# Optimization experiments

Hardware: AMD Instinct MI355X
Metric: run time of the kernel (lower is better)

The kernel has to match this reference:

```python
import jax
import jax.numpy as jnp
from jax import lax
import numpy as np

D_MODEL = 1024
BATCH = 32
SEQ = 2048
DEPTH = 4

GRID_W = 64
N_MIXERS = 3
HEAD_DIM = 64
D_FF = 4 * D_MODEL
D_PLE = 256
NA_HEADS = D_MODEL // HEAD_DIM
NA_KH_MAX = 8
NA_KW = 16
GQA_HEADS = D_MODEL // HEAD_DIM
GQA_KV_HEADS = GQA_HEADS // 4
GQA_GROUP = GQA_HEADS // GQA_KV_HEADS
Q_BLOCK = 128
ROPE_THETA = 10000.0
ML_HEADS = 8
ML_DV = D_MODEL // ML_HEADS
ML_DQK = ML_DV // 2
ML_CHUNK = 64
N_A = (DEPTH + N_MIXERS - 1) // N_MIXERS
N_B = (DEPTH + N_MIXERS - 2) // N_MIXERS
N_C = DEPTH // N_MIXERS
DN_ALPHA = (2 * DEPTH) ** 0.25
DN_BETA = (8 * DEPTH) ** -0.25
EPS = 1e-6


def layer_norm(x, g, b):
    xf = x.astype(jnp.float32)
    mu = jnp.mean(xf, -1, keepdims=True)
    var = jnp.mean(jnp.square(xf - mu), -1, keepdims=True)
    return ((xf - mu) * lax.rsqrt(var + EPS) * g.astype(jnp.float32) + b.astype(jnp.float32)).astype(x.dtype)


def rms_norm(x, g):
    xf = x.astype(jnp.float32)
    return xf * lax.rsqrt(jnp.mean(jnp.square(xf), -1, keepdims=True) + EPS) * g.astype(jnp.float32)


def neighborhood_attention(x, w_qkv, rpb, w_o):
    bsz, seq, _ = x.shape
    rows = seq // GRID_W
    kh = min(NA_KH_MAX, rows)
    qkv = (x @ w_qkv).reshape(bsz, rows, GRID_W, 3, NA_HEADS, HEAD_DIM)
    q = qkv[:, :, :, 0] * HEAD_DIM ** -0.5
    k = qkv[:, :, :, 1]
    v = qkv[:, :, :, 2]
    col = np.arange(GRID_W)
    c0 = np.clip(col - NA_KW // 2, 0, GRID_W - NA_KW)
    col_in = (col[None, :] >= c0[:, None]) & (col[None, :] < c0[:, None] + NA_KW)
    dc = np.clip(col[None, :] - col[:, None], 1 - NA_KW, NA_KW - 1) + NA_KW - 1

    def row_block(r):
        r0 = jnp.clip(r - kh // 2, 0, rows - kh)
        q_r = lax.dynamic_index_in_dim(q, r, axis=1, keepdims=False)
        k_b = lax.dynamic_slice_in_dim(k, r0, kh, axis=1)
        v_b = lax.dynamic_slice_in_dim(v, r0, kh, axis=1)
        s = jnp.einsum('bqhd,bakhd->bhqak', q_r, k_b, preferred_element_type=jnp.float32)
        dr = r0 + jnp.arange(kh) - r + NA_KH_MAX - 1
        bias = rpb[:, dr[None, :, None], dc[:, None, :]].astype(jnp.float32)
        s = jnp.where(col_in[:, None, :], s + bias, -jnp.inf)
        pr = jax.nn.softmax(s, axis=(-2, -1))
        return jnp.einsum('bhqak,bakhd->bqhd', pr.astype(v.dtype), v_b)

    out = lax.map(row_block, jnp.arange(rows))
    return jnp.moveaxis(out, 0, 1).reshape(bsz, seq, D_MODEL) @ w_o


def axial_rope_tables(seq):
    t = jnp.arange(seq)
    row = (t // GRID_W).astype(jnp.float32)
    col = (t % GRID_W).astype(jnp.float32)
    n_pairs = HEAD_DIM // 4
    inv = ROPE_THETA ** (-jnp.arange(n_pairs, dtype=jnp.float32) / n_pairs)
    ang = jnp.concatenate([row[:, None] * inv, col[:, None] * inv], -1)
    return jnp.cos(ang), jnp.sin(ang)


def apply_rope(x, cos, sin):
    shape = (x.shape[1],) + (1,) * (x.ndim - 3) + (cos.shape[-1],)
    c = cos.reshape(shape)
    s = sin.reshape(shape)
    x0, x1 = x[..., 0::2], x[..., 1::2]
    return jnp.stack([x0 * c - x1 * s, x0 * s + x1 * c], -1).reshape(x.shape)


def gqa_axial(x, w_qkv, q_norm, k_norm, w_o):
    bsz, seq, _ = x.shape
    kvd = GQA_KV_HEADS * HEAD_DIM
    qkv = x @ w_qkv
    q = qkv[..., :D_MODEL].reshape(bsz, seq, GQA_KV_HEADS, GQA_GROUP, HEAD_DIM)
    k = qkv[..., D_MODEL:D_MODEL + kvd].reshape(bsz, seq, GQA_KV_HEADS, HEAD_DIM)
    v = qkv[..., D_MODEL + kvd:].reshape(bsz, seq, GQA_KV_HEADS, HEAD_DIM)
    cos, sin = axial_rope_tables(seq)
    q = (apply_rope(rms_norm(q, q_norm), cos, sin) * HEAD_DIM ** -0.5).astype(x.dtype)
    k = apply_rope(rms_norm(k, k_norm), cos, sin).astype(x.dtype)
    n_blk = seq // Q_BLOCK
    qb = jnp.moveaxis(q.reshape(bsz, n_blk, Q_BLOCK, GQA_KV_HEADS, GQA_GROUP, HEAD_DIM), 1, 0)

    def block(q_blk):
        s = jnp.einsum('bqkgd,bskd->bkgqs', q_blk, k, preferred_element_type=jnp.float32)
        pr = jax.nn.softmax(s, axis=-1)
        return jnp.einsum('bkgqs,bskd->bqkgd', pr.astype(v.dtype), v)

    out = lax.map(block, qb)
    return jnp.moveaxis(out, 0, 1).reshape(bsz, seq, D_MODEL) @ w_o


def mlstm_scan(q, k, v, log_i, log_f):
    bsz, nh, seq, dqk = q.shape
    dv = v.shape[-1]
    nc, L = seq // ML_CHUNK, ML_CHUNK
    qc, kc, vc = [jnp.moveaxis(a.reshape(bsz, nh, nc, L, a.shape[-1]), 2, 0) for a in (q, k, v)]
    ic, fc = [jnp.moveaxis(a.reshape(bsz, nh, nc, L), 2, 0) for a in (log_i, log_f)]
    tri = jnp.tril(jnp.ones((L, L), bool))

    def step(carry, xs):
        C, n, m = carry
        q_, k_, v_, li, lf = xs
        b = jnp.cumsum(lf, axis=-1)
        d = jnp.where(tri, b[..., :, None] - b[..., None, :] + li[..., None, :], -jnp.inf)
        inter = b + m[..., None]
        m_t = jnp.maximum(jnp.max(d, -1), inter)
        w = jnp.exp(d - m_t[..., None])
        s_inter = jnp.exp(inter - m_t)
        qk = jnp.einsum('bhtd,bhsd->bhts', q_, k_) * w
        num = s_inter[..., None] * jnp.einsum('bhtd,bhdv->bhtv', q_, C) + jnp.einsum('bhts,bhsv->bhtv', qk, v_)
        den = s_inter * jnp.einsum('bhtd,bhd->bht', q_, n) + jnp.sum(qk, -1)
        h = num / jnp.maximum(jnp.abs(den), jnp.exp(-m_t))[..., None]
        b_last = b[..., -1]
        g = b_last[..., None] - b + li
        m_new = jnp.maximum(b_last + m, jnp.max(g, -1))
        decay = jnp.exp(b_last + m - m_new)
        wk = jnp.exp(g - m_new[..., None])[..., None] * k_
        C_new = decay[..., None, None] * C + jnp.einsum('bhsd,bhsv->bhdv', wk, v_)
        n_new = decay[..., None] * n + jnp.sum(wk, -2)
        return (C_new, n_new, m_new), h

    init = (jnp.zeros((bsz, nh, dqk, dv), jnp.float32), jnp.zeros((bsz, nh, dqk), jnp.float32),
            jnp.zeros((bsz, nh), jnp.float32))
    _, h = lax.scan(step, init, (qc, kc, vc, ic, fc))
    return jnp.moveaxis(h, 0, 2).reshape(bsz, nh, seq, dv)


def mlstm_mixer(x, w_in, b_gates, norm_g, w_o):
    bsz, seq, _ = x.shape
    qk_w = ML_HEADS * ML_DQK
    z = x @ w_in

    def heads(a, dh):
        return a.reshape(bsz, seq, ML_HEADS, dh).transpose(0, 2, 1, 3).astype(jnp.float32)

    q = heads(z[..., :qk_w], ML_DQK) * ML_DQK ** -0.5
    k = heads(z[..., qk_w:2 * qk_w], ML_DQK)
    v = heads(z[..., 2 * qk_w:2 * qk_w + D_MODEL], ML_DV)
    o = jax.nn.sigmoid(z[..., 2 * qk_w + D_MODEL:2 * qk_w + 2 * D_MODEL].astype(jnp.float32))
    gates = (z[..., 2 * qk_w + 2 * D_MODEL:].astype(jnp.float32) + b_gates.astype(jnp.float32))
    gates = gates.reshape(bsz, seq, 4, ML_HEADS).transpose(2, 0, 3, 1)
    i_fw, f_fw, i_bw, f_bw = gates[0], gates[1], gates[2], gates[3]
    h_fw = mlstm_scan(q, k, v, i_fw, jax.nn.log_sigmoid(f_fw))
    flip = lambda a: jnp.flip(a, axis=2)
    h_bw = flip(mlstm_scan(flip(q), flip(k), flip(v), flip(i_bw), flip(jax.nn.log_sigmoid(f_bw))))
    h = (h_fw + h_bw).transpose(0, 2, 1, 3)
    h = rms_norm(h, norm_g.reshape(ML_HEADS, ML_DV)).reshape(bsz, seq, D_MODEL)
    return (o * h).astype(x.dtype) @ w_o


def setup_inputs(seed: int = 0) -> dict:
    key = jax.random.key(seed)
    ks = jax.random.split(key, 24)
    f32 = jnp.float32

    def dense(k, shape, scale=1.0):
        return jax.random.normal(k, shape, f32) * (shape[-2] ** -0.5) * scale

    def gain(k, shape):
        return 1.0 + 0.02 * jax.random.normal(k, shape, f32)

    def small(k, shape):
        return 0.02 * jax.random.normal(k, shape, f32)

    x = jax.random.normal(ks[0], (BATCH, SEQ, D_MODEL), f32)
    p = jax.random.normal(ks[1], (DEPTH, BATCH, SEQ, D_PLE), f32)
    na_scale = jnp.concatenate([jnp.ones((2 * D_MODEL,), f32), jnp.full((D_MODEL,), DN_BETA, f32)])
    na_w_qkv = dense(ks[2], (N_A, D_MODEL, 3 * D_MODEL)) * na_scale
    na_rpb = small(ks[3], (N_A, NA_HEADS, 2 * NA_KH_MAX - 1, 2 * NA_KW - 1))
    na_w_o = dense(ks[4], (N_A, D_MODEL, D_MODEL), DN_BETA)
    kvd = GQA_KV_HEADS * HEAD_DIM
    gq_scale = jnp.concatenate([jnp.ones((D_MODEL + kvd,), f32), jnp.full((kvd,), DN_BETA, f32)])
    gq_w_qkv = dense(ks[5], (N_B, D_MODEL, D_MODEL + 2 * kvd)) * gq_scale
    gq_q_norm = gain(ks[6], (N_B, HEAD_DIM))
    gq_k_norm = gain(ks[7], (N_B, HEAD_DIM))
    gq_w_o = dense(ks[8], (N_B, D_MODEL, D_MODEL), DN_BETA)
    ml_cols = 2 * ML_HEADS * ML_DQK + 2 * D_MODEL + 4 * ML_HEADS
    ml_w_in = dense(ks[9], (N_C, D_MODEL, ml_cols))
    f_bias = jnp.linspace(3.0, 6.0, ML_HEADS, dtype=f32)
    zero_b = jnp.zeros((ML_HEADS,), f32)
    ml_b_gates = (0.1 * jax.random.normal(ks[10], (N_C, 4, ML_HEADS), f32)
                  + jnp.stack([zero_b, f_bias, zero_b, f_bias])).reshape(N_C, 4 * ML_HEADS)
    ml_norm_g = gain(ks[11], (N_C, D_MODEL))
    ml_w_o = dense(ks[12], (N_C, D_MODEL, D_MODEL), DN_BETA)
    ln1_g = gain(ks[13], (DEPTH, D_MODEL))
    ln1_b = small(ks[14], (DEPTH, D_MODEL))
    w_ff1 = dense(ks[15], (DEPTH, D_MODEL, D_FF))
    w_ff2 = dense(ks[16], (DEPTH, D_FF, D_MODEL), DN_BETA)
    ln2_g = gain(ks[17], (DEPTH, D_MODEL))
    ln2_b = small(ks[18], (DEPTH, D_MODEL))
    w_ple_gate = dense(ks[19], (DEPTH, D_MODEL, D_MODEL))
    w_ple_proj = dense(ks[20], (DEPTH, D_PLE, D_MODEL), DN_BETA)
    return {'x': x, 'p': p, 'na_w_qkv': na_w_qkv, 'na_rpb': na_rpb, 'na_w_o': na_w_o,
            'gq_w_qkv': gq_w_qkv, 'gq_q_norm': gq_q_norm, 'gq_k_norm': gq_k_norm, 'gq_w_o': gq_w_o,
            'ml_w_in': ml_w_in, 'ml_b_gates': ml_b_gates, 'ml_norm_g': ml_norm_g, 'ml_w_o': ml_w_o,
            'ln1_g': ln1_g, 'ln1_b': ln1_b, 'w_ff1': w_ff1, 'w_ff2': w_ff2, 'ln2_g': ln2_g, 'ln2_b': ln2_b,
            'w_ple_gate': w_ple_gate, 'w_ple_proj': w_ple_proj}


def reference(x, p, na_w_qkv, na_rpb, na_w_o, gq_w_qkv, gq_q_norm, gq_k_norm, gq_w_o,
              ml_w_in, ml_b_gates, ml_norm_g, ml_w_o, ln1_g, ln1_b, w_ff1, w_ff2, ln2_g, ln2_b,
              w_ple_gate, w_ple_proj):
    for i in range(DEPTH):
        kind, j = i % N_MIXERS, i // N_MIXERS
        if kind == 0:
            mix = neighborhood_attention(x, na_w_qkv[j], na_rpb[j], na_w_o[j])
        elif kind == 1:
            mix = gqa_axial(x, gq_w_qkv[j], gq_q_norm[j], gq_k_norm[j], gq_w_o[j])
        else:
            mix = mlstm_mixer(x, ml_w_in[j], ml_b_gates[j], ml_norm_g[j], ml_w_o[j])
        x = layer_norm(DN_ALPHA * x + mix, ln1_g[i], ln1_b[i])
        hid = jnp.square(jax.nn.relu(x @ w_ff1[i]))
        ple = jax.nn.sigmoid(x @ w_ple_gate[i]) * (p[i] @ w_ple_proj[i])
        x = layer_norm(DN_ALPHA * x + hid @ w_ff2[i] + ple, ln2_g[i], ln2_b[i])
    return x
```

## Files before the change

### kernel.hip

```cpp
#include <hip/hip_runtime.h>
#include <hip/hip_cooperative_groups.h>
#include <cstdio>
#include <cstdint>
namespace cg = cooperative_groups;
namespace pg8 {
#define PG8_LAS __attribute__((address_space(3)))
typedef unsigned short bf16_t;
typedef short bf16x8 __attribute__((ext_vector_type(8)));
typedef float f32x4 __attribute__((ext_vector_type(4)));
typedef unsigned u32x4 __attribute__((ext_vector_type(4)));
constexpr int BM = 256, BK = 64, HALF = 128, HTB = HALF * BK * 2  , STAGE_BYTES = 8 * HTB, NXCD = 8, WGM = 8;

__host__ __device__ __forceinline__ int lds_byte(int r, int c) { const int st = (r >> 4) * 2 + (c >> 5), rr = r & 15, cc = c & 31, ob = rr * 64 + cc * 2; return st * 1024 + (ob ^ (((ob >> 9) & 1) << 5)); }
__host__ __device__ __forceinline__ void stage_rc(int b, int& R, int& C) { const int st = b / 1024, sb = b % 1024, swz = sb ^ (((sb >> 9) & 1) << 5); R = (st >> 1) * 16 + swz / 64; C = (st & 1) * 32 + (swz % 64) / 2; }
__host__ __device__ __forceinline__ int perm32(int rho) { const int n = rho >> 4, i = rho & 15; return 8 * (i >> 2) + 4 * n + (i & 3); }

struct Unit { int pm, pn; };
struct Gemm { const bf16_t* A; const bf16_t* Bt; int M, N, K; };

struct StaticOrder {
    int nM, nN, nwg, G, c;
    __host__ __device__ void init(int M, int N, int G_, int c_) { nM = M / BM; nN = N / BM; nwg = nM * nN; G = G_; c = c_; }
    __host__ __device__ bool next(int i, Unit& u) const {
        const long L = (long)i * G + c; if (L >= nwg) return false;
// ... 8 lines not shown
__device__ __forceinline__ unsigned cvt_pk_bf16(float lo, float hi) { unsigned r; asm volatile("v_cvt_pk_bf16_f32 %0, %1, %2" : "=v"(r) : "v"(lo), "v"(hi)); return r; }
typedef float f32x2 __attribute__((ext_vector_type(2)));
__device__ __forceinline__ float bf2f(unsigned short h) { return __uint_as_float(((unsigned)h) << 16); }
__device__ __forceinline__ float sigmoidf_(float x) { return 1.0f / (1.0f + __expf(-x)); }
struct EpiPlain {
    static constexpr bool PERM = true, AFTER_DRAIN = false;
    bf16_t* O; int ldc; int scale_cols; float scale;
    __device__ __forceinline__ void operator()(const f32x4 (&acc)[2][2][4][2], const Unit& u, int wr, int wc, int fr, int fq) const {
        const int row0 = u.pm * BM + wr * 64 + fr, col0 = u.pn * BM + wc * 32 + 8 * fq;
        const float sc = (u.pn * BM < scale_cols) ? scale : 1.f;
#pragma unroll
        for (int ai = 0; ai < 2; ++ai)
#pragma unroll
            for (int m = 0; m < 4; ++m) { bf16_t* rowp = O + (size_t)(row0 + ai * HALF + m * 16) * ldc + col0;
#pragma unroll
                for (int bj = 0; bj < 2; ++bj) { f32x4 v0 = acc[ai][bj][m][0] * sc, v1 = acc[ai][bj][m][1] * sc;
                    u32x4 w; w.x = cvt_pk_bf16(v0[0], v0[1]); w.y = cvt_pk_bf16(v0[2], v0[3]); w.z = cvt_pk_bf16(v1[0], v1[1]); w.w = cvt_pk_bf16(v1[2], v1[3]);
                    *(u32x4*)(rowp + bj * HALF) = w; } }
    }
};
struct EpiMl {
    static constexpr bool PERM = true, AFTER_DRAIN = false;
    bf16_t* O; float* gates; const float* bias;
    __device__ __forceinline__ void operator()(const f32x4 (&acc)[2][2][4][2], const Unit& u, int wr, int wc, int fr, int fq) const {
        const int row0 = u.pm * BM + wr * 64 + fr;
        if (u.pn < 12) {
            const int col0 = u.pn * BM + wc * 32 + 8 * fq; const float sc = (u.pn < 2) ? 0.125f : 1.f;
#pragma unroll
            for (int ai = 0; ai < 2; ++ai)
#pragma unroll
                for (int m = 0; m < 4; ++m) { bf16_t* rowp = O + (size_t)(row0 + ai * HALF + m * 16) * 3072 + col0;
#pragma unroll
                    for (int bj = 0; bj < 2; ++bj) { f32x4 v0 = acc[ai][bj][m][0] * sc, v1 = acc[ai][bj][m][1] * sc;
                        u32x4 w; w.x = cvt_pk_bf16(v0[0], v0[1]); w.y = cvt_pk_bf16(v0[2], v0[3]); w.z = cvt_pk_bf16(v1[0], v1[1]); w.w = cvt_pk_bf16(v1[2], v1[3]);
                        *(u32x4*)(rowp + bj * HALF) = w; } }
        } else if (wc == 0) {
            const f32x4 b0 = *(const f32x4*)(bias + 8 * fq), b1 = *(const f32x4*)(bias + 8 * fq + 4);
#pragma unroll
            for (int ai = 0; ai < 2; ++ai)
#pragma unroll
                for (int m = 0; m < 4; ++m) { float* gp = gates + (size_t)(row0 + ai * HALF + m * 16) * 32 + 8 * fq;
                    *(f32x4*)gp = acc[ai][0][m][0] + b0; *(f32x4*)(gp + 4) = acc[ai][0][m][1] + b1; }
        }
    }
};
struct EpiFf1 {
    static constexpr bool PERM = true, AFTER_DRAIN = false;
    bf16_t* H; bf16_t* PP;
    __device__ __forceinline__ void operator()(const f32x4 (&acc)[2][2][4][2], const Unit& u, int wr, int wc, int fr, int fq) const {
        const int row0 = u.pm * BM + wr * 64 + fr;
        if (u.pn < 16) {
            const int col0 = u.pn * BM + wc * 32 + 8 * fq;
#pragma unroll
            for (int ai = 0; ai < 2; ++ai)
#pragma unroll
                for (int m = 0; m < 4; ++m) { bf16_t* rowp = H + (size_t)(row0 + ai * HALF + m * 16) * 4096 + col0;
#pragma unroll
                    for (int bj = 0; bj < 2; ++bj) { f32x4 v0 = acc[ai][bj][m][0], v1 = acc[ai][bj][m][1];
#pragma unroll
                        for (int e = 0; e < 4; ++e) { const float a = fmaxf(v0[e], 0.f), b = fmaxf(v1[e], 0.f); v0[e] = a * a; v1[e] = b * b; }
                        u32x4 w; w.x = cvt_pk_bf16(v0[0], v0[1]); w.y = cvt_pk_bf16(v0[2], v0[3]); w.z = cvt_pk_bf16(v1[0], v1[1]); w.w = cvt_pk_bf16(v1[2], v1[3]);
                        *(u32x4*)(rowp + bj * HALF) = w; } }
        } else {
            const int col0 = (u.pn - 16) * BM + wc * 32 + 8 * fq;
#pragma unroll
            for (int ai = 0; ai < 2; ++ai)
#pragma unroll
                for (int m = 0; m < 4; ++m) { bf16_t* rowp = PP + (size_t)(row0 + ai * HALF + m * 16) * 1024 + col0;
#pragma unroll
                    for (int bj = 0; bj < 2; ++bj) { f32x4 v0 = acc[ai][bj][m][0], v1 = acc[ai][bj][m][1];
                        const u32x4 pp = *(const u32x4*)(rowp + bj * HALF);
                        const unsigned pw[4] = {pp.x, pp.y, pp.z, pp.w};
#pragma unroll
                        for (int e = 0; e < 2; ++e) {
                            v0[2 * e]     = sigmoidf_(v0[2 * e])     * __uint_as_float(pw[e] << 16);
                            v0[2 * e + 1] = sigmoidf_(v0[2 * e + 1]) * __uint_as_float(pw[e] & 0xffff0000u);
                            v1[2 * e]     = sigmoidf_(v1[2 * e])     * __uint_as_float(pw[2 + e] << 16);
                            v1[2 * e + 1] = sigmoidf_(v1[2 * e + 1]) * __uint_as_float(pw[2 + e] & 0xffff0000u); }
                        u32x4 w; w.x = cvt_pk_bf16(v0[0], v0[1]); w.y = cvt_pk_bf16(v0[2], v0[3]); w.z = cvt_pk_bf16(v1[0], v1[1]); w.w = cvt_pk_bf16(v1[2], v1[3]);
                        *(u32x4*)(rowp + bj * HALF) = w; } }
        }
    }
};
struct EpiResid {
    static constexpr bool PERM = false, AFTER_DRAIN = false;
    const float* res; float* out; const bf16_t* ple; float alpha;
    __device__ __forceinline__ void operator()(const f32x4 (&acc)[2][2][4][2], const Unit& u, int wr, int wc, int fr, int fq) const {
        const int row0 = u.pm * BM + wr * 64 + fr, col0 = u.pn * BM + wc * 32 + 4 * fq;
#pragma unroll
        for (int ai = 0; ai < 2; ++ai)
#pragma unroll
            for (int m = 0; m < 4; ++m) { const size_t off = (size_t)(row0 + ai * HALF + m * 16) * 1024 + col0;
#pragma unroll
                for (int bj = 0; bj < 2; ++bj)
#pragma unroll
                    for (int n = 0; n < 2; ++n) { const size_t o2 = off + bj * HALF + n * 16;
                        const f32x4 r = *(const f32x4*)(res + o2); f32x4 v = acc[ai][bj][m][n] + r * alpha;
                        if (ple) { const unsigned long long pw = *(const unsigned long long*)(ple + o2); const unsigned lo = (unsigned)pw, hi = (unsigned)(pw >> 32);
                            v[0] += __uint_as_float(lo << 16); v[1] += __uint_as_float(lo & 0xffff0000u); v[2] += __uint_as_float(hi << 16); v[3] += __uint_as_float(hi & 0xffff0000u); }
                        *(f32x4*)(out + o2) = v; } }
    }
};
template <class Epi, class Sched, bool ALIGN_EPI = false, bool SP2 = false>
__device__ __forceinline__ void gemm_phase(PG8_LAS unsigned char* lds, const Gemm g, const Sched& S, const Epi& E) {
    const int tid = threadIdx.x, wid = __builtin_amdgcn_readfirstlane(tid >> 6), lane = tid & 63, wr = wid >> 2, wc = wid & 3, fr = lane & 15, fq = lane >> 4;
    const int K = g.K, nt = K / BK;
    unsigned voffA[2], voffB[2];
#pragma unroll
    for (int i = 0; i < 2; ++i) { int R, C; stage_rc(tid * 16 + i * 8192, R, C); const int Rb = Epi::PERM ? ((R & ~31) + perm32(R & 31)) : R;
        voffA[i] = (unsigned)(R * K + C) * 2u; voffB[i] = (unsigned)(Rb * K + C) * 2u; }
    const size_t kstep = (size_t)(BK * 2);
    const size_t hstep = (size_t)HALF * K * 2;
    const size_t tstep = 2 * hstep;
    const unsigned ldsw = (unsigned)wid * 1024u;
    const int aoff = lds_byte(wr * 64 + fr, fq * 8), boff = lds_byte(wc * 32 + fr, fq * 8);
#define PG8_SA(b, h) (((b) * 2 + (h)) * HTB)
#define PG8_SB(b, h) ((4 + (b) * 2 + (h)) * HTB)
#define PG8_STAGE(bufoff, gbase, voff) do { _Pragma("unroll") for (int _i = 0; _i < 2; ++_i) \
        __builtin_amdgcn_global_load_lds((const unsigned*)((const char*)(gbase) + (voff)[_i]), (PG8_LAS unsigned*)(lds + (bufoff) + ldsw + _i * 8192), 16, 0, 0); } while (0)
#define PG8_LDA(dst, b, h) do { _Pragma("unroll") for (int m = 0; m < 4; ++m) _Pragma("unroll") for (int k = 0; k < 2; ++k) dst[m][k] = *(const PG8_LAS bf16x8*)(lds + PG8_SA(b, h) + aoff + m * 2048 + k * 1024); } while (0)
#define PG8_LDB(dst, b, h) do { _Pragma("unroll") for (int n = 0; n < 2; ++n) _Pragma("unroll") for (int k = 0; k < 2; ++k) dst[n][k] = *(const PG8_LAS bf16x8*)(lds + PG8_SB(b, h) + boff + n * 2048 + k * 1024); } while (0)
#define PG8_MMA(ai, bj, At, Bt) do { __builtin_amdgcn_s_setprio(1); _Pragma("unroll") for (int m = 0; m < 4; ++m) _Pragma("unroll") for (int n = 0; n < 2; ++n) _Pragma("unroll") for (int k = 0; k < 2; ++k) \
        acc[ai][bj][m][n] = __builtin_amdgcn_mfma_f32_16x16x32_bf16(Bt[n][k], At[m][k], acc[ai][bj][m][n], 0, 0, 0); __builtin_amdgcn_s_setprio(0); } while (0)
#define PG8_WAIT_V(n) asm volatile("s_waitcnt vmcnt(" #n ")" ::: "memory")
#define PG8_WAIT_L(n) asm volatile("s_waitcnt lgkmcnt(" #n ")" ::: "memory")
#define PG8_BAR __builtin_amdgcn_s_barrier()
#define PG8_SCHED __builtin_amdgcn_sched_barrier(0)
    Unit cur, nxt; int ui = 0;
    if (!S.next(0, cur)) return;
    f32x4 acc[2][2][4][2];
#pragma unroll
    for (int a = 0; a < 2; ++a)
#pragma unroll
        for (int b = 0; b < 2; ++b)
#pragma unroll
            for (int m = 0; m < 4; ++m)
#pragma unroll
                for (int n = 0; n < 2; ++n) acc[a][b][m][n] = (f32x4){0.f, 0.f, 0.f, 0.f};
    bf16x8 At[4][2], B0[2][2], B1[2][2];
    const char* cA = (const char*)g.A + (size_t)cur.pm * tstep; const char* cB = (const char*)g.Bt + (size_t)cur.pn * tstep;
    S.a_ready(cur);
    if constexpr (SP2) {
        PG8_STAGE(PG8_SB(0, 0), cB, voffB); PG8_STAGE(PG8_SB(0, 1), cB + hstep, voffB); PG8_STAGE(PG8_SA(0, 0), cA, voffA); PG8_STAGE(PG8_SA(0, 1), cA + hstep, voffA);
        if (wr == 1) PG8_BAR;
        PG8_WAIT_V(2); PG8_BAR;
        PG8_STAGE(PG8_SB(1, 0), cB + kstep, voffB); PG8_STAGE(PG8_SA(1, 0), cA + kstep, voffA); PG8_STAGE(PG8_SB(1, 1), cB + hstep + kstep, voffB);
        PG8_WAIT_V(6); PG8_BAR;
    } else {
        PG8_STAGE(PG8_SB(0, 0), cB, voffB); PG8_STAGE(PG8_SA(0, 0), cA, voffA); PG8_STAGE(PG8_SB(0, 1), cB + hstep, voffB); PG8_STAGE(PG8_SA(0, 1), cA + hstep, voffA);
        if (wr == 1) PG8_BAR;
        PG8_WAIT_V(4); PG8_BAR;
        PG8_STAGE(PG8_SB(1, 0), cB + kstep, voffB); PG8_STAGE(PG8_SA(1, 0), cA + kstep, voffA); PG8_STAGE(PG8_SB(1, 1), cB + hstep + kstep, voffB);
        PG8_WAIT_V(6); PG8_BAR;
    }
    for (;;) {
        const bool has_next = S.next(ui + 1, nxt);
        const char* nA = has_next ? (const char*)g.A + (size_t)nxt.pm * tstep : cA; const char* nB = has_next ? (const char*)g.Bt + (size_t)nxt.pn * tstep : cB;
        for (int t = 0; t < nt; t += 2) {
            const bool last = (t == nt - 2);
            const char* a1 = cA + (size_t)(t + 1) * kstep;
            const char* a2 = last ? nA : cA + (size_t)(t + 2) * kstep; const char* b2 = last ? nB : cB + (size_t)(t + 2) * kstep;
            const char* a3 = a2 + kstep; const char* b3 = b2 + kstep;
            if (last && has_next) S.a_ready(nxt);
            if constexpr (SP2) {
            PG8_LDB(B0, 0, 0); PG8_LDB(B1, 0, 1); PG8_SCHED; PG8_LDA(At, 0, 0); PG8_STAGE(PG8_SA(1, 1), a1 + hstep, voffA);
            PG8_WAIT_V(8); PG8_WAIT_L(0); PG8_BAR; PG8_MMA(0, 0, At, B0); PG8_MMA(0, 1, At, B1); PG8_BAR; PG8_SCHED;
            PG8_LDA(At, 0, 1); PG8_STAGE(PG8_SB(0, 0), b2, voffB); PG8_STAGE(PG8_SB(0, 1), b2 + hstep, voffB); PG8_STAGE(PG8_SA(0, 0), a2, voffA);
            PG8_WAIT_V(8); PG8_WAIT_L(0); PG8_BAR; PG8_MMA(1, 0, At, B0); PG8_MMA(1, 1, At, B1); PG8_BAR; PG8_SCHED;
            PG8_LDB(B0, 1, 0); PG8_LDB(B1, 1, 1); PG8_SCHED; PG8_LDA(At, 1, 0); PG8_STAGE(PG8_SA(0, 1), a2 + hstep, voffA);
            PG8_WAIT_V(8); PG8_WAIT_L(0); PG8_BAR; PG8_MMA(0, 0, At, B0); PG8_MMA(0, 1, At, B1); PG8_BAR; PG8_SCHED;
            PG8_LDA(At, 1, 1); PG8_STAGE(PG8_SB(1, 0), b3, voffB); PG8_STAGE(PG8_SB(1, 1), b3 + hstep, voffB); PG8_STAGE(PG8_SA(1, 0), a3, voffA);
            PG8_WAIT_V(8); PG8_WAIT_L(0); PG8_BAR; PG8_MMA(1, 0, At, B0); PG8_MMA(1, 1, At, B1); PG8_BAR; PG8_SCHED;
            } else {
            PG8_LDB(B0, 0, 0); PG8_SCHED; PG8_LDA(At, 0, 0); PG8_STAGE(PG8_SA(1, 1), a1 + hstep, voffA);
            PG8_WAIT_L(8); PG8_BAR; PG8_WAIT_L(0); PG8_MMA(0, 0, At, B0); PG8_BAR; PG8_SCHED;
            PG8_LDB(B1, 0, 1); PG8_STAGE(PG8_SB(0, 0), b2, voffB);
            PG8_BAR; PG8_WAIT_L(0); PG8_MMA(0, 1, At, B1); PG8_BAR;
            PG8_LDA(At, 0, 1); PG8_STAGE(PG8_SA(0, 0), a2, voffA);
            PG8_BAR; PG8_WAIT_L(0); PG8_MMA(1, 0, At, B0); PG8_BAR; PG8_SCHED;
            PG8_STAGE(PG8_SB(0, 1), b2 + hstep, voffB);
            PG8_WAIT_V(6); PG8_BAR; PG8_MMA(1, 1, At, B1); PG8_BAR;
            PG8_LDB(B0, 1, 0); PG8_SCHED; PG8_LDA(At, 1, 0); PG8_STAGE(PG8_SA(0, 1), a2 + hstep, voffA);
            PG8_WAIT_L(8); PG8_BAR; PG8_WAIT_L(0); PG8_MMA(0, 0, At, B0); PG8_BAR; PG8_SCHED;
// ... 273 lines not shown
constexpr int NWAVES = 8;
#ifndef DEPTH_
#define DEPTH_ 4
#endif
constexpr int M = 65536, D = 1024, SEQ = 2048, NBATCH = 32, FF = 4096, DPLE = 256, DEPTH = DEPTH_;
constexpr float DN_ALPHA = 1.6817928305074290f;
constexpr float LN_EPS = 1e-6f;
constexpr size_t MiB = 1u << 20;
constexpr size_t WS_W = 2 * MiB;
constexpr size_t WS_WIN = WS_W, WS_WO = WS_W + 28 * MiB, WS_W1G = WS_W + 36 * MiB, WS_W2 = WS_W + 76 * MiB, WS_WP = WS_W + 108 * MiB;
constexpr size_t WS_XN = 114 * MiB;
constexpr size_t WS_PB = 242 * MiB;
constexpr size_t WS_GATES = 274 * MiB;
constexpr size_t WS_QKV = 282 * MiB;
constexpr size_t WS_O = 698 * MiB;
constexpr size_t WS_PP = 826 * MiB;
constexpr size_t WS_H = 282 * MiB;
constexpr size_t WS_END = 954 * MiB;
constexpr int LDS_BYTES = 147456;

#define GAS __attribute__((address_space(1)))
#define LAS __attribute__((address_space(3)))
typedef unsigned short bf16;
typedef unsigned v4u __attribute__((ext_vector_type(4)));
typedef float f32x4 __attribute__((ext_vector_type(4)));
typedef short bf16x8 __attribute__((ext_vector_type(8)));
#define LDS_WAIT() asm volatile("s_waitcnt lgkmcnt(0)" ::: "memory")
__device__ __forceinline__ unsigned f2bf(float f) { unsigned u = __builtin_bit_cast(unsigned, f); return (u + 0x7fffu + ((u >> 16) & 1u)) >> 16; }
__device__ __forceinline__ unsigned pk2(float lo, float hi) { return f2bf(lo) | (f2bf(hi) << 16); }
__device__ __forceinline__ float bf2f(unsigned short h) { return __uint_as_float(((unsigned)h) << 16); }
__device__ __forceinline__ f32x4 mfma16(bf16x8 a, bf16x8 b, f32x4 c) { return __builtin_amdgcn_mfma_f32_16x16x32_bf16(a, b, c, 0, 0, 0); }
__device__ __forceinline__ float wave_sum(float v) {
#pragma unroll
    for (int o = 1; o < 64; o <<= 1) v += __shfl_xor(v, o);
    return v;
}

struct Args { const float* in[21]; float* out; unsigned char* ws; int skip, pad; };

__device__ __forceinline__ void p0_transpose_item(const float* W, int K, int N, bf16* WT, int row_off, LAS float* scr, int item, int lane) {
    const int nblk = N / 32, kb = item / nblk, nb = item % nblk, k0 = 64 * kb, n0 = 32 * nb;
#pragma unroll 8
    for (int i = 0; i < 32; ++i) { const int kk = 2 * i + (lane >> 5); scr[kk * 33 + (lane & 31)] = W[(size_t)(k0 + kk) * N + n0 + (lane & 31)]; }
    LDS_WAIT(); asm volatile("" ::: "memory");
    const int c = lane & 7;
#pragma unroll
    for (int j = 0; j < 4; ++j) { const int n = (lane >> 3) + 8 * j; const LAS float* s = scr + (8 * c) * 33 + n;
        v4u o; o.x = pk2(s[0 * 33], s[1 * 33]); o.y = pk2(s[2 * 33], s[3 * 33]); o.z = pk2(s[4 * 33], s[5 * 33]); o.w = pk2(s[6 * 33], s[7 * 33]);
        *(v4u*)(WT + (size_t)(row_off + n0 + n) * K + k0 + 8 * c) = o; }
    LDS_WAIT(); asm volatile("" ::: "memory");
}
struct WDesc { const float* src; int K, N; bf16* dst; int row_off; };
__device__ __forceinline__ WDesc wdesc(const Args& a, int idx) {
    const int l = idx / 6, kind = idx % 6; WDesc w; unsigned char* ws = a.ws;
    if (kind == 0) { w.K = 1024; w.row_off = 0; w.dst = (bf16*)(ws + WS_WIN + (size_t)l * 7 * MiB);
        if (l == 0) { w.src = a.in[2]; w.N = 3072; } else if (l == 1) { w.src = a.in[5]; w.N = 1536; } else if (l == 2) { w.src = a.in[9]; w.N = 3104; } else { w.src = a.in[2] + (size_t)1024 * 3072; w.N = 3072; } }
    else if (kind == 1) { w.K = 1024; w.N = 1024; w.row_off = 0; w.dst = (bf16*)(ws + WS_WO + (size_t)l * 2 * MiB);
        w.src = (l == 0) ? a.in[4] : (l == 1) ? a.in[8] : (l == 2) ? a.in[12] : a.in[4] + (size_t)1024 * 1024; }
    else if (kind == 2) { w.K = 1024; w.N = 4096; w.row_off = 0; w.dst = (bf16*)(ws + WS_W1G + (size_t)l * 10 * MiB); w.src = a.in[15] + (size_t)l * 1024 * 4096; }
    else if (kind == 3) { w.K = 1024; w.N = 1024; w.row_off = 4096; w.dst = (bf16*)(ws + WS_W1G + (size_t)l * 10 * MiB); w.src = a.in[19] + (size_t)l * 1024 * 1024; }
    else if (kind == 4) { w.K = 4096; w.N = 1024; w.row_off = 0; w.dst = (bf16*)(ws + WS_W2 + (size_t)l * 8 * MiB); w.src = a.in[16] + (size_t)l * 4096 * 1024; }
    else { w.K = 256; w.N = 1024; w.row_off = 0; w.dst = (bf16*)(ws + WS_WP + (size_t)l * (MiB / 2)); w.src = a.in[20] + (size_t)l * 256 * 1024; }
    return w;
}
__device__ __forceinline__ void cvt_rows(const float* src, bf16* dst, size_t n, int G) {
    const size_t nth = (size_t)G * 512, n8 = n / 8;
    for (size_t i = (size_t)blockIdx.x * 512 + threadIdx.x; i < n8; i += nth) {
        const f32x4 a = *(const f32x4*)(src + i * 8), b = *(const f32x4*)(src + i * 8 + 4);
        v4u o; o.x = pk2(a[0], a[1]); o.y = pk2(a[2], a[3]); o.z = pk2(b[0], b[1]); o.w = pk2(b[2], b[3]);
        *(v4u*)(dst + i * 8) = o; }
}
__device__ __forceinline__ void prologue_phase(const Args& a, LAS unsigned char* lds, int G) {
    const int tid = threadIdx.x, lane = tid & 63, wave = tid >> 6;
    LAS float* scr = (LAS float*)(lds + wave * 16384);
    const int gw = blockIdx.x * NWAVES + wave, NGW = G * NWAVES;
    for (int idx = 0; idx < 24; ++idx) { const WDesc w = wdesc(a, idx); const int nitems = (w.K / 64) * (w.N / 32);
        for (int it = gw; it < nitems; it += NGW) p0_transpose_item(w.src, w.K, w.N, w.dst, w.row_off, scr, it, lane); }
    {
        v4u* z = (v4u*)((bf16*)(a.ws + WS_WIN + (size_t)2 * 7 * MiB) + (size_t)3104 * 1024); const size_t n16 = (size_t)224 * 1024 * 2 / 16;
        for (size_t i = (size_t)blockIdx.x * 512 + tid; i < n16; i += (size_t)G * 512) z[i] = (v4u){0u, 0u, 0u, 0u}; }
    cvt_rows(a.in[0], (bf16*)(a.ws + WS_XN), (size_t)M * D, G);
    cvt_rows(a.in[1], (bf16*)(a.ws + WS_PB), (size_t)M * DPLE, G);
}
__device__ __forceinline__ void ln_phase(float* zx, const float* g, const float* bta, bf16* XN, int G) {
    const int lane = threadIdx.x & 63, wave = threadIdx.x >> 6; const int gw = blockIdx.x * NWAVES + wave, NGW = G * NWAVES;
    f32x4 gv[4], bv[4];
#pragma unroll
    for (int j = 0; j < 4; ++j) { gv[j] = *(const f32x4*)(g + 4 * lane + 256 * j); bv[j] = *(const f32x4*)(bta + 4 * lane + 256 * j); }
    for (int m = gw; m < M; m += NGW) {
        f32x4* xr = (f32x4*)(zx + (size_t)m * D) + lane; f32x4 v[4]; float s = 0.f;
#pragma unroll
        for (int j = 0; j < 4; ++j) { v[j] = xr[64 * j]; s += (v[j][0] + v[j][1]) + (v[j][2] + v[j][3]); }
        const float mean = wave_sum(s) * (1.f / D); float s2 = 0.f;
#pragma unroll
        for (int j = 0; j < 4; ++j) { v[j] = v[j] - mean; s2 += (v[j][0] * v[j][0] + v[j][1] * v[j][1]) + (v[j][2] * v[j][2] + v[j][3] * v[j][3]); }
        const float rstd = 1.f / sqrtf(wave_sum(s2) * (1.f / D) + LN_EPS);
        unsigned long long* o8 = (unsigned long long*)(XN + (size_t)m * D) + lane;
#pragma unroll
        for (int j = 0; j < 4; ++j) { const f32x4 y = v[j] * rstd * gv[j] + bv[j]; xr[64 * j] = y;
            o8[64 * j] = (unsigned long long)pk2(y[0], y[1]) | ((unsigned long long)pk2(y[2], y[3]) << 32); }
    }
}
__device__ __forceinline__ void na_phase(const bf16* QKV, const float* rpb, bf16* O, LAS unsigned char* lds, int G) {
    const int tid = threadIdx.x, lane = tid & 63, wave = tid >> 6, l15 = lane & 15, quad = lane >> 4;
    LAS bf16* vt = (LAS bf16*)(lds + wave * 5120);
    const int gw = blockIdx.x * NWAVES + wave, NGW = G * NWAVES;
    for (int uid = gw; uid < 65536; uid += NGW) {
        const int jq = uid & 3, h = (uid >> 2) & 15, r = (uid >> 6) & 31, b = uid >> 11;
        const int r0 = min(max(r - 4, 0), 24);
        const int kc0 = (jq == 0) ? 0 : (jq == 1) ? 8 : (jq == 2) ? 24 : 32;
        const size_t tokb = (size_t)b * 2048;
        const int c = jq * 16 + l15, c0 = min(max(c - 8, 0), 48);
        const bf16* qp = QKV + (tokb + r * 64 + c) * 3072 + h * 64 + quad * 8;
        const bf16x8 qf0 = *(const bf16x8*)qp, qf1 = *(const bf16x8*)(qp + 32);
        const float* rp = rpb + h * (15 * 31);
        f32x4 sc[8][2];
        float mx = -INFINITY;
#pragma unroll
        for (int a = 0; a < 8; ++a) {
            const int dr = r0 + a - r + 7;
#pragma unroll
            for (int cb = 0; cb < 2; ++cb) {
                const bf16* kp = QKV + (tokb + (r0 + a) * 64 + kc0 + cb * 16 + l15) * 3072 + 1024 + h * 64 + quad * 8;
                const bf16x8 k0 = *(const bf16x8*)kp, k1 = *(const bf16x8*)(kp + 32);
                f32x4 acc = {0.f, 0.f, 0.f, 0.f};
                acc = mfma16(k0, qf0, acc); acc = mfma16(k1, qf1, acc);
#pragma unroll
                for (int j = 0; j < 4; ++j) { const int kc = kc0 + cb * 16 + quad * 4 + j; const bool valid = (kc >= c0) && (kc < c0 + 16);
                    const int dc = min(max(kc - c + 15, 0), 30);
                    const float bias = rp[dr * 31 + dc];
                    acc[j] = valid ? acc[j] + bias : -INFINITY; mx = fmaxf(mx, acc[j]); }
                sc[a][cb] = acc;
            }
        }
        mx = fmaxf(mx, __shfl_xor(mx, 16)); mx = fmaxf(mx, __shfl_xor(mx, 32));
        float sum = 0.f;
#pragma unroll
        for (int a = 0; a < 8; ++a)
#pragma unroll
            for (int cb = 0; cb < 2; ++cb)
#pragma unroll
                for (int j = 0; j < 4; ++j) { const float p = __expf(sc[a][cb][j] - mx); sc[a][cb][j] = p; sum += p; }
        sum += __shfl_xor(sum, 16); sum += __shfl_xor(sum, 32);
        f32x4 o[4];
#pragma unroll
        for (int db = 0; db < 4; ++db) o[db] = (f32x4){0.f, 0.f, 0.f, 0.f};
        const int key = lane >> 1, half = lane & 1;
        const int kperm = (key < 16) ? ((key >> 2) * 8 + (key & 3)) : (((key - 16) >> 2) * 8 + 4 + (key & 3));
#pragma unroll
        for (int a = 0; a < 8; ++a) {
            const bf16* vp = QKV + (tokb + (r0 + a) * 64 + kc0 + key) * 3072 + 2048 + h * 64 + half * 32;
            bf16x8 vv[4];
#pragma unroll
            for (int i = 0; i < 4; ++i) vv[i] = *(const bf16x8*)(vp + 8 * i);
#pragma unroll
            for (int i = 0; i < 4; ++i)
#pragma unroll
                for (int e = 0; e < 8; ++e) vt[(half * 32 + i * 8 + e) * 40 + kperm] = (bf16)vv[i][e];
            LDS_WAIT();
            bf16x8 pb;
            { const unsigned w0 = pk2(sc[a][0][0], sc[a][0][1]), w1 = pk2(sc[a][0][2], sc[a][0][3]), w2 = pk2(sc[a][1][0], sc[a][1][1]), w3 = pk2(sc[a][1][2], sc[a][1][3]);
              const v4u w = {w0, w1, w2, w3}; pb = __builtin_bit_cast(bf16x8, w); }
#pragma unroll
            for (int db = 0; db < 4; ++db) { const bf16x8 vf = *(const LAS bf16x8*)(vt + (db * 16 + l15) * 40 + quad * 8); o[db] = mfma16(vf, pb, o[db]); }
            LDS_WAIT();
        }
        const float inv = 1.0f / sum;
        bf16* op = O + (tokb + r * 64 + c) * 1024 + h * 64 + quad * 4;
#pragma unroll
        for (int db = 0; db < 4; ++db) { const unsigned long long w = (unsigned long long)pk2(o[db][0] * inv, o[db][1] * inv) | ((unsigned long long)pk2(o[db][2] * inv, o[db][3] * inv) << 32);
            *(unsigned long long*)(op + db * 16) = w; }
    }
}
__device__ __forceinline__ void gq_normrope_phase(bf16* QKV, const float* qn, const float* kn, int G) {
    const size_t total = (size_t)M * 20 * 8, nth = (size_t)G * 512;
    for (size_t g = (size_t)blockIdx.x * 512 + threadIdx.x; g < total; g += nth) {
        const size_t item = g >> 3; const int l8 = (int)(g & 7); const size_t tok = item / 20; const int hv = (int)(item % 20);
        bf16* p = QKV + tok * 1536 + hv * 64 + l8 * 8;
        const v4u raw = *(const v4u*)p; const unsigned rw[4] = {raw.x, raw.y, raw.z, raw.w};
        float x[8]; float ss = 0.f;
#pragma unroll
        for (int e = 0; e < 4; ++e) { x[2 * e] = __uint_as_float(rw[e] << 16); x[2 * e + 1] = __uint_as_float(rw[e] & 0xffff0000u); ss += x[2 * e] * x[2 * e] + x[2 * e + 1] * x[2 * e + 1]; }
        ss += __shfl_xor(ss, 1); ss += __shfl_xor(ss, 2); ss += __shfl_xor(ss, 4);
// ... 145 lines not shown
#define XB_SPIN_CAP (1u << 18)

__device__ __forceinline__ unsigned xb_ld(unsigned* p)              { return __hip_atomic_load(p, __ATOMIC_RELAXED, __HIP_MEMORY_SCOPE_AGENT); }
__device__ __forceinline__ unsigned xb_add(unsigned* p, unsigned v) { return __hip_atomic_fetch_add(p, v, __ATOMIC_RELAXED, __HIP_MEMORY_SCOPE_AGENT); }
__device__ __forceinline__ unsigned xb_xcc_id() { return (unsigned)__builtin_amdgcn_s_getreg((3 << 11) | 20) & 0xFu; }
#define XB_SPIN(cond, bar) do { unsigned _sp = 0; while (cond) { __builtin_amdgcn_s_sleep(1); \
    if ((++_sp & 255u) == 0u) { if (xb_ld(&(bar)[XB_TMO])) break; if (_sp > XB_SPIN_CAP) { atomicAdd(&(bar)[XB_TMO], 1u); break; } } } } while (0)

struct XcdBarrier {
    unsigned* bar; unsigned x;
    volatile LAS unsigned* st;
};

__device__ __forceinline__ XcdBarrier xcd_barrier_post(unsigned* bar, volatile LAS unsigned* st) {
    XcdBarrier b; b.bar = bar; b.x = xb_xcc_id(); b.st = st;
    if (threadIdx.x == 0) (void)xb_add(&bar[XB_XCNT(b.x)], 1u);
    return b;
}
__device__ __forceinline__ void xcd_barrier_complete(unsigned* bar, unsigned x, unsigned& nloc, unsigned& nx) {
    const unsigned G = gridDim.x * gridDim.y * gridDim.z;
    unsigned sum, cnt, mine, sp = 0u;
    for (;;) {
        sum = 0u; cnt = 0u; mine = 0u;
#pragma unroll
        for (unsigned j = 0; j < 16; ++j) { const unsigned c = xb_ld(&bar[XB_XCNT(j)]); sum += c; cnt += (c > 0u) ? 1u : 0u; mine = (j == x) ? c : mine; }
        if (sum == G) break;
        __builtin_amdgcn_s_sleep(1);
        if ((++sp & 255u) == 0u) { if (xb_ld(&bar[XB_TMO])) break; if (sp > XB_SPIN_CAP) { atomicAdd(&bar[XB_TMO], 1u); break; } }
    }
    nloc = mine > 0u ? mine : 1u; nx = cnt > 0u ? cnt : 1u;
}

__device__ __forceinline__ void xcd_barrier(const XcdBarrier& b) {
    asm volatile("s_waitcnt vmcnt(0)" ::: "memory");
    __syncthreads();
    if (threadIdx.x == 0) {
        unsigned* bar = b.bar;
        __builtin_amdgcn_s_waitcnt(0);
        unsigned nloc = b.st[0], nx = b.st[1];
        if (nloc == 0u) { xcd_barrier_complete(bar, b.x, nloc, nx); b.st[0] = nloc; b.st[1] = nx; }
        const unsigned old = xb_add(&bar[XB_XSUB(b.x)], 1u);
        const unsigned gen = old / nloc;
        if (old + 1u == (gen + 1u) * nloc) {
            __builtin_amdgcn_fence(__ATOMIC_RELEASE, "agent");
            asm volatile("s_waitcnt vmcnt(0)" ::: "memory");
            const unsigned og = xb_add(&bar[XB_TOP], 1u);
            const unsigned tg = og / nx;
            if (og + 1u == (tg + 1u) * nx) xb_add(&bar[XB_TOPGEN], 1u);
            else XB_SPIN(xb_ld(&bar[XB_TOPGEN]) == tg, bar);
            __builtin_amdgcn_fence(__ATOMIC_ACQUIRE, "agent");
            xb_add(&bar[XB_XGEN(b.x)], 1u);
            asm volatile("s_waitcnt vmcnt(0)" ::: "memory");
        } else {
            XB_SPIN(xb_ld(&bar[XB_XGEN(b.x)]) == gen, bar);
            __builtin_amdgcn_fence(__ATOMIC_ACQUIRE, "agent");
            asm volatile("s_waitcnt vmcnt(0)" ::: "memory");
        }
    }
    __syncthreads();
}

#define GSYNC() xcd_barrier(bar)
#define SKIP(bit) ((skipmask >> (bit)) & 1)
template <int L> __device__ __forceinline__ void layer_program(const Args& a, LAS unsigned char* lds, unsigned char* lds_raw, const int G, const XcdBarrier& bar, const int skipmask) {
    constexpr int kind = L % 3;
    unsigned char* ws = a.ws;
    bf16* XN = (bf16*)(ws + WS_XN); bf16* QKV = (bf16*)(ws + WS_QKV); bf16* OB = (bf16*)(ws + WS_O); bf16* PP = (bf16*)(ws + WS_PP); bf16* HB = (bf16*)(ws + WS_H);
    if (!SKIP(1)) { const bf16* Win = (const bf16*)(ws + WS_WIN + (size_t)L * 7 * MiB);
        if constexpr (kind == 2) { pg8::Gemm g{XN, Win, M, 3328, D}; pg8::StaticOrder S; S.init(M, 3328, G, (int)blockIdx.x);
            pg8::EpiMl E{QKV, (float*)(ws + WS_GATES), a.in[10]};
            pg8::gemm_phase<pg8::EpiMl, pg8::StaticOrder, true, true>(lds, g, S, E); }
        else { constexpr int N = (kind == 0) ? 3072 : 1536; pg8::Gemm g{XN, Win, M, N, D}; pg8::StaticOrder S; S.init(M, N, G, (int)blockIdx.x);
            pg8::EpiPlain E{QKV, N, (kind == 0) ? 1024 : 0, 0.125f};
            pg8::gemm_phase<pg8::EpiPlain, pg8::StaticOrder, true, true>(lds, g, S, E); } }
    if (!SKIP(2)) { pg8::Gemm g{(const bf16*)(ws + WS_PB), (const bf16*)(ws + WS_WP + (size_t)L * (MiB / 2)), M, D, DPLE}; pg8::StaticOrder S; S.init(M, D, G, (int)blockIdx.x);
        pg8::EpiPlain E{PP, D, 0, 1.f};
        pg8::gemm_phase<pg8::EpiPlain, pg8::StaticOrder, true, true>(lds, g, S, E); }
    GSYNC();
    if constexpr (kind == 1) { if (!SKIP(3)) gq_normrope_phase(QKV, a.in[6], a.in[7], G); GSYNC(); }
    if (!SKIP(4)) {
        if constexpr (kind == 0) na_phase(QKV, a.in[3] + (size_t)(L / 3) * 16 * 15 * 31, OB, lds, G);
        else if constexpr (kind == 1) { const attn_body::AttnTensors AT{(const attn_body::bf16*)QKV, (const attn_body::bf16*)(QKV + 1024), (const attn_body::bf16*)(QKV + 1280), (attn_body::bf16*)OB};
            const attn_body::StaticOrder S(G, (int)blockIdx.x); attn_body::attn_phase<attn_body::StaticOrder>((char*)lds_raw, AT, S); }
        else ml_phase(QKV, (const float*)(ws + WS_GATES), a.in[11], XN, OB, lds, G);
    }
    GSYNC();
    if (!SKIP(5)) { pg8::Gemm g{OB, (const bf16*)(ws + WS_WO + (size_t)L * 2 * MiB), M, D, D}; pg8::StaticOrder S; S.init(M, D, G, (int)blockIdx.x);
        pg8::EpiResid E{(L == 0) ? a.in[0] : (const float*)a.out, a.out, nullptr, DN_ALPHA};
        pg8::gemm_phase<pg8::EpiResid, pg8::StaticOrder, true, true>(lds, g, S, E); }
    GSYNC();
    if (!SKIP(6)) ln_phase(a.out, a.in[13] + (size_t)L * D, a.in[14] + (size_t)L * D, XN, G);
    GSYNC();
    if (!SKIP(7)) { pg8::Gemm g{XN, (const bf16*)(ws + WS_W1G + (size_t)L * 10 * MiB), M, FF + D, D}; pg8::StaticOrder S; S.init(M, FF + D, G, (int)blockIdx.x);
        pg8::EpiFf1 E{HB, PP};
        pg8::gemm_phase<pg8::EpiFf1, pg8::StaticOrder, true, true>(lds, g, S, E); }
    GSYNC();
    if (!SKIP(8)) { pg8::Gemm g{HB, (const bf16*)(ws + WS_W2 + (size_t)L * 8 * MiB), M, D, FF}; pg8::StaticOrder S; S.init(M, D, G, (int)blockIdx.x);
        pg8::EpiResid E{(const float*)a.out, a.out, PP, DN_ALPHA};
        pg8::gemm_phase<pg8::EpiResid, pg8::StaticOrder, true, true>(lds, g, S, E); }
    GSYNC();
    if (!SKIP(9)) { ln_phase(a.out, a.in[17] + (size_t)L * D, a.in[18] + (size_t)L * D, XN, G);
        if constexpr (L + 1 < DEPTH) cvt_rows(a.in[1] + (size_t)(L + 1) * M * DPLE, (bf16*)(ws + WS_PB), (size_t)M * DPLE, G); }
    if constexpr (L + 1 < DEPTH) GSYNC();
}
__global__ void __launch_bounds__(NWAVES * 64, 2) fwd_megakernel(Args a) {
    extern __shared__ __attribute__((aligned(16))) unsigned char lds_raw[];
    LAS unsigned char* lds = (LAS unsigned char*)lds_raw;
    cg::grid_group grid = cg::this_grid();
    const int G = gridDim.x;
    { volatile LAS unsigned* z = (volatile LAS unsigned*)(lds + 131072); if (threadIdx.x < 64) z[threadIdx.x] = 0u; }
    __syncthreads();
    const XcdBarrier bar = xcd_barrier_post((unsigned*)a.ws + 4096, (volatile LAS unsigned*)(lds + 131072 + 64));
#ifdef PROBE_SKIP
    {
        const int skipmask = a.skip;
        if (!SKIP(0)) prologue_phase(a, lds, G);
        GSYNC();
        layer_program<0>(a, lds, lds_raw, G, bar, skipmask); GSYNC();
        layer_program<1>(a, lds, lds_raw, G, bar, skipmask); GSYNC();
        layer_program<2>(a, lds, lds_raw, G, bar, skipmask); GSYNC();
        layer_program<3>(a, lds, lds_raw, G, bar, skipmask); GSYNC();
    }
#endif
    {
        const int skipmask = a.pad;
        if (!SKIP(0)) prologue_phase(a, lds, G);
        grid.sync();
        layer_program<0>(a, lds, lds_raw, G, bar, skipmask);
        layer_program<1>(a, lds, lds_raw, G, bar, skipmask);
        layer_program<2>(a, lds, lds_raw, G, bar, skipmask);
        layer_program<3>(a, lds, lds_raw, G, bar, skipmask);
    }
}
#undef SKIP

extern "C" void kernel_launch(void* const* d_in, const int* in_sizes, int n_in, void* d_out, int out_size, void* d_ws, size_t ws_size, hipStream_t stream) {
    static int grid = 0;
    if (grid == 0) {
        if (n_in != 21 || out_size != M * D || ws_size < WS_END) { fprintf(stderr, "kernel_launch: unexpected shapes (n_in %d, out %d, ws %zu)\n", n_in, out_size, ws_size); grid = -1; return; }
        int dev = 0, cus = 0, per_cu = 0;
        hipGetDevice(&dev); hipDeviceGetAttribute(&cus, hipDeviceAttributeMultiprocessorCount, dev);
        if (hipFuncSetAttribute((const void*)fwd_megakernel, hipFuncAttributeMaxDynamicSharedMemorySize, LDS_BYTES) != hipSuccess) { fprintf(stderr, "kernel_launch: hipFuncSetAttribute failed\n"); grid = -1; return; }
        if (hipOccupancyMaxActiveBlocksPerMultiprocessor(&per_cu, (const void*)fwd_megakernel, NWAVES * 64, LDS_BYTES) != hipSuccess || per_cu < 1) per_cu = 1;
        (void)hipGetLastError();
        grid = cus * per_cu;
        fprintf(stderr, "kernel_launch: grid %d (cus %d x %d)\n", grid, cus, per_cu);
    }
    if (grid < 0) return;
    Args a{};
    for (int i = 0; i < 21; ++i) a.in[i] = (const float*)d_in[i];
    a.out = (float*)d_out; a.ws = (unsigned char*)d_ws;
#ifdef PROBE_SKIP
    a.skip = PROBE_SKIP;
#else
    a.skip = 0;
#endif
    a.pad = 0;
    if (hipMemsetAsync(d_ws, 0, 65536, stream) != hipSuccess) { fprintf(stderr, "kernel_launch: hipMemsetAsync failed\n"); return; }
    void* args[] = {&a};
    const hipError_t e = hipLaunchCooperativeKernel((const void*)fwd_megakernel, dim3(grid), dim3(NWAVES * 64), args, LDS_BYTES, stream);
    if (e != hipSuccess) fprintf(stderr, "kernel_launch: cooperative launch failed: %s (grid %d)\n", hipGetErrorString(e), grid);
}
```

Measured before the change: 11.38 ms.

## Keep residual stream in bf16 in place, dropping fp32 residual round-trips

The residual stream now stays in the bf16 XN buffer. The output-projection and FF2 epilogues read the residual as bf16 and overwrite it in place, using a permuted column layout with 8 contiguous values per lane. LayerNorm reads and writes bf16 in place and emits fp32 to the output only after the last layer. This roughly halves residual read and write traffic in the epilogues and layernorms and removes the separate fp32 buffer, at the cost of rounding the residual to bf16 every layer. The mLSTM phase is also repointed to the output buffer as scratch.

```diff
diff --git a/kernel.hip b/kernel.hip
--- a/kernel.hip
+++ b/kernel.hip
@@ -114,23 +114,25 @@
         }
     }
 };
-struct EpiResid {
-    static constexpr bool PERM = false, AFTER_DRAIN = false;
-    const float* res; float* out; const bf16_t* ple; float alpha;
+struct EpiResidBf {
+    static constexpr bool PERM = true, AFTER_DRAIN = false;
+    bf16_t* X; const bf16_t* ple; float alpha;
     __device__ __forceinline__ void operator()(const f32x4 (&acc)[2][2][4][2], const Unit& u, int wr, int wc, int fr, int fq) const {
-        const int row0 = u.pm * BM + wr * 64 + fr, col0 = u.pn * BM + wc * 32 + 4 * fq;
+        const int row0 = u.pm * BM + wr * 64 + fr, col0 = u.pn * BM + wc * 32 + 8 * fq;
 #pragma unroll
         for (int ai = 0; ai < 2; ++ai)
 #pragma unroll
             for (int m = 0; m < 4; ++m) { const size_t off = (size_t)(row0 + ai * HALF + m * 16) * 1024 + col0;
 #pragma unroll
-                for (int bj = 0; bj < 2; ++bj)
-#pragma unroll
-                    for (int n = 0; n < 2; ++n) { const size_t o2 = off + bj * HALF + n * 16;
-                        const f32x4 r = *(const f32x4*)(res + o2); f32x4 v = acc[ai][bj][m][n] + r * alpha;
-                        if (ple) { const unsigned long long pw = *(const unsigned long long*)(ple + o2); const unsigned lo = (unsigned)pw, hi = (unsigned)(pw >> 32);
-                            v[0] += __uint_as_float(lo << 16); v[1] += __uint_as_float(lo & 0xffff0000u); v[2] += __uint_as_float(hi << 16); v[3] += __uint_as_float(hi & 0xffff0000u); }
-                        *(f32x4*)(out + o2) = v; } }
+                for (int bj = 0; bj < 2; ++bj) { f32x4 v0 = acc[ai][bj][m][0], v1 = acc[ai][bj][m][1];
+                    const u32x4 r = *(const u32x4*)(X + off + bj * HALF);
+                    v0[0] += alpha * __uint_as_float(r.x << 16); v0[1] += alpha * __uint_as_float(r.x & 0xffff0000u); v0[2] += alpha * __uint_as_float(r.y << 16); v0[3] += alpha * __uint_as_float(r.y & 0xffff0000u);
+                    v1[0] += alpha * __uint_as_float(r.z << 16); v1[1] += alpha * __uint_as_float(r.z & 0xffff0000u); v1[2] += alpha * __uint_as_float(r.w << 16); v1[3] += alpha * __uint_as_float(r.w & 0xffff0000u);
+                    if (ple) { const u32x4 p = *(const u32x4*)(ple + off + bj * HALF);
+                        v0[0] += __uint_as_float(p.x << 16); v0[1] += __uint_as_float(p.x & 0xffff0000u); v0[2] += __uint_as_float(p.y << 16); v0[3] += __uint_as_float(p.y & 0xffff0000u);
+                        v1[0] += __uint_as_float(p.z << 16); v1[1] += __uint_as_float(p.z & 0xffff0000u); v1[2] += __uint_as_float(p.w << 16); v1[3] += __uint_as_float(p.w & 0xffff0000u); }
+                    u32x4 w; w.x = cvt_pk_bf16(v0[0], v0[1]); w.y = cvt_pk_bf16(v0[2], v0[3]); w.z = cvt_pk_bf16(v1[0], v1[1]); w.w = cvt_pk_bf16(v1[2], v1[3]);
+                    *(u32x4*)(X + off + bj * HALF) = w; } }
     }
 };
 template <class Epi, class Sched, bool ALIGN_EPI = false, bool SP2 = false>
@@ -570,23 +572,31 @@
     cvt_rows(a.in[0], (bf16*)(a.ws + WS_XN), (size_t)M * D, G);
     cvt_rows(a.in[1], (bf16*)(a.ws + WS_PB), (size_t)M * DPLE, G);
 }
-__device__ __forceinline__ void ln_phase(float* zx, const float* g, const float* bta, bf16* XN, int G) {
+__device__ __forceinline__ void ln_phase_bf(bf16* X, const float* g, const float* bta, float* outf, int G) {
     const int lane = threadIdx.x & 63, wave = threadIdx.x >> 6; const int gw = blockIdx.x * NWAVES + wave, NGW = G * NWAVES;
     f32x4 gv[4], bv[4];
 #pragma unroll
-    for (int j = 0; j < 4; ++j) { gv[j] = *(const f32x4*)(g + 4 * lane + 256 * j); bv[j] = *(const f32x4*)(bta + 4 * lane + 256 * j); }
+    for (int j = 0; j < 4; ++j) { const int c = (j >> 1) * 512 + 8 * lane + (j & 1) * 4; gv[j] = *(const f32x4*)(g + c); bv[j] = *(const f32x4*)(bta + c); }
     for (int m = gw; m < M; m += NGW) {
-        f32x4* xr = (f32x4*)(zx + (size_t)m * D) + lane; f32x4 v[4]; float s = 0.f;
-#pragma unroll
-        for (int j = 0; j < 4; ++j) { v[j] = xr[64 * j]; s += (v[j][0] + v[j][1]) + (v[j][2] + v[j][3]); }
+        bf16* xr = X + (size_t)m * D + 8 * lane;
+        const v4u r0 = *(const v4u*)xr, r1 = *(const v4u*)(xr + 512);
+        f32x4 v[4];
+        v[0] = (f32x4){__uint_as_float(r0.x << 16), __uint_as_float(r0.x & 0xffff0000u), __uint_as_float(r0.y << 16), __uint_as_float(r0.y & 0xffff0000u)};
+        v[1] = (f32x4){__uint_as_float(r0.z << 16), __uint_as_float(r0.z & 0xffff0000u), __uint_as_float(r0.w << 16), __uint_as_float(r0.w & 0xffff0000u)};
+        v[2] = (f32x4){__uint_as_float(r1.x << 16), __uint_as_float(r1.x & 0xffff0000u), __uint_as_float(r1.y << 16), __uint_as_float(r1.y & 0xffff0000u)};
+        v[3] = (f32x4){__uint_as_float(r1.z << 16), __uint_as_float(r1.z & 0xffff0000u), __uint_as_float(r1.w << 16), __uint_as_float(r1.w & 0xffff0000u)};
+        float s = 0.f;
+#pragma unroll
+        for (int j = 0; j < 4; ++j) s += (v[j][0] + v[j][1]) + (v[j][2] + v[j][3]);
         const float mean = wave_sum(s) * (1.f / D); float s2 = 0.f;
 #pragma unroll
         for (int j = 0; j < 4; ++j) { v[j] = v[j] - mean; s2 += (v[j][0] * v[j][0] + v[j][1] * v[j][1]) + (v[j][2] * v[j][2] + v[j][3] * v[j][3]); }
         const float rstd = 1.f / sqrtf(wave_sum(s2) * (1.f / D) + LN_EPS);
-        unsigned long long* o8 = (unsigned long long*)(XN + (size_t)m * D) + lane;
-#pragma unroll
-        for (int j = 0; j < 4; ++j) { const f32x4 y = v[j] * rstd * gv[j] + bv[j]; xr[64 * j] = y;
-            o8[64 * j] = (unsigned long long)pk2(y[0], y[1]) | ((unsigned long long)pk2(y[2], y[3]) << 32); }
+#pragma unroll
+        for (int j = 0; j < 4; ++j) v[j] = v[j] * rstd * gv[j] + bv[j];
+        if (outf) { float* o = outf + (size_t)m * D + 8 * lane; *(f32x4*)o = v[0]; *(f32x4*)(o + 4) = v[1]; *(f32x4*)(o + 512) = v[2]; *(f32x4*)(o + 516) = v[3]; }
+        else { *(v4u*)xr = (v4u){pk2(v[0][0], v[0][1]), pk2(v[0][2], v[0][3]), pk2(v[1][0], v[1][1]), pk2(v[1][2], v[1][3])};
+               *(v4u*)(xr + 512) = (v4u){pk2(v[2][0], v[2][1]), pk2(v[2][2], v[2][3]), pk2(v[3][0], v[3][1]), pk2(v[3][2], v[3][3])}; }
     }
 }
 __device__ __forceinline__ void na_phase(const bf16* QKV, const float* rpb, bf16* O, LAS unsigned char* lds, int G) {
@@ -898,24 +908,24 @@
         if constexpr (kind == 0) na_phase(QKV, a.in[3] + (size_t)(L / 3) * 16 * 15 * 31, OB, lds, G);
         else if constexpr (kind == 1) { const attn_body::AttnTensors AT{(const attn_body::bf16*)QKV, (const attn_body::bf16*)(QKV + 1024), (const attn_body::bf16*)(QKV + 1280), (attn_body::bf16*)OB};
             const attn_body::StaticOrder S(G, (int)blockIdx.x); attn_body::attn_phase<attn_body::StaticOrder>((char*)lds_raw, AT, S); }
-        else ml_phase(QKV, (const float*)(ws + WS_GATES), a.in[11], XN, OB, lds, G);
+        else ml_phase(QKV, (const float*)(ws + WS_GATES), a.in[11], (bf16*)a.out, OB, lds, G);
     }
     GSYNC();
     if (!SKIP(5)) { pg8::Gemm g{OB, (const bf16*)(ws + WS_WO + (size_t)L * 2 * MiB), M, D, D}; pg8::StaticOrder S; S.init(M, D, G, (int)blockIdx.x);
-        pg8::EpiResid E{(L == 0) ? a.in[0] : (const float*)a.out, a.out, nullptr, DN_ALPHA};
-        pg8::gemm_phase<pg8::EpiResid, pg8::StaticOrder, true, true>(lds, g, S, E); }
+        pg8::EpiResidBf E{XN, nullptr, DN_ALPHA};
+        pg8::gemm_phase<pg8::EpiResidBf, pg8::StaticOrder, true, true>(lds, g, S, E); }
     GSYNC();
-    if (!SKIP(6)) ln_phase(a.out, a.in[13] + (size_t)L * D, a.in[14] + (size_t)L * D, XN, G);
+    if (!SKIP(6)) ln_phase_bf(XN, a.in[13] + (size_t)L * D, a.in[14] + (size_t)L * D, nullptr, G);
     GSYNC();
     if (!SKIP(7)) { pg8::Gemm g{XN, (const bf16*)(ws + WS_W1G + (size_t)L * 10 * MiB), M, FF + D, D}; pg8::StaticOrder S; S.init(M, FF + D, G, (int)blockIdx.x);
         pg8::EpiFf1 E{HB, PP};
         pg8::gemm_phase<pg8::EpiFf1, pg8::StaticOrder, true, true>(lds, g, S, E); }
     GSYNC();
     if (!SKIP(8)) { pg8::Gemm g{HB, (const bf16*)(ws + WS_W2 + (size_t)L * 8 * MiB), M, D, FF}; pg8::StaticOrder S; S.init(M, D, G, (int)blockIdx.x);
-        pg8::EpiResid E{(const float*)a.out, a.out, PP, DN_ALPHA};
-        pg8::gemm_phase<pg8::EpiResid, pg8::StaticOrder, true, true>(lds, g, S, E); }
+        pg8::EpiResidBf E{XN, PP, DN_ALPHA};
+        pg8::gemm_phase<pg8::EpiResidBf, pg8::StaticOrder, true, true>(lds, g, S, E); }
     GSYNC();
-    if (!SKIP(9)) { ln_phase(a.out, a.in[17] + (size_t)L * D, a.in[18] + (size_t)L * D, XN, G);
+    if (!SKIP(9)) { ln_phase_bf(XN, a.in[17] + (size_t)L * D, a.in[18] + (size_t)L * D, (L + 1 < DEPTH) ? nullptr : a.out, G);
         if constexpr (L + 1 < DEPTH) cvt_rows(a.in[1] + (size_t)(L + 1) * M * DPLE, (bf16*)(ws + WS_PB), (size_t)M * DPLE, G); }
     if constexpr (L + 1 < DEPTH) GSYNC();
 }
```

Result: faster. 10.51 ms (-7.7%).
